# Performance work log

Measured on AMD Instinct MI355X. Metric: run time of the kernel, lower is better.

The kernel has to match this reference:

```python
"""One layer of a parallel-branch hybrid decoder trunk plus final RMSNorm.

x: (BATCH, SEQ, D_MODEL) float32 -> returns (BATCH, SEQ, D_MODEL).
Layer: h += W_out( sig(g_a) * P_a(HGRN2(n)) + sig(g_b) * P_b(FoX(n)) ), n = RMSNorm(h)
       h += ConvGLU-FFN(RMSNorm(h))
out = RMSNorm_final(h). All token mixers are causal.
"""
import jax, jax.numpy as jnp
from jax import lax
import numpy as np

D_MODEL = 1024
BATCH = 4
SEQ = 8192
DEPTH = 1

HG_HEADS = 8
HG_KEY_DIM = 128
HG_VAL_DIM = D_MODEL // HG_HEADS
HG_CHUNK = 64
FOX_HEADS = 16
FOX_HEAD_DIM = 64
FOX_BLOCK = 128
FOX_F_BIAS_INIT = 2.0
D_FF = 2816
CONV_WIDTH = 3
EPS = 1e-6

HG_QK = HG_HEADS * HG_KEY_DIM
HG_V = HG_HEADS * HG_VAL_DIM
FOX_W = FOX_HEADS * FOX_HEAD_DIM
SPLITS = (HG_QK, HG_QK, HG_V, HG_V, FOX_W, FOX_W, FOX_W, FOX_HEADS, D_MODEL, D_MODEL)
D_IN = sum(SPLITS)


def rms_norm(x, g):
    xf = x.astype(jnp.float32)
    y = xf * lax.rsqrt(jnp.mean(xf * xf, axis=-1, keepdims=True) + EPS)
    return (y * g.astype(jnp.float32)).astype(x.dtype)


def hgrn2_mixer(q, f_logit, i, g, lb, g_norm):
    '''HGRN2: S_t = diag(f_t) S_{t-1} + (1 - f_t) outer i_t, o_t = S_t^T q_t, chunkwise.
    q, f_logit: (B,S,HG_QK); i, g: (B,S,HG_V); lb: (HG_QK,) lower bound of the forget gate.'''
    B, S, _ = q.shape
    n_chunks = S // HG_CHUNK
    f32 = jnp.float32
    q = jax.nn.silu(q.astype(f32))
    f = lb + (1.0 - lb) * jax.nn.sigmoid(f_logit.astype(f32))
    k = 1.0 - f
    log_f = jnp.log(f)

    def chunks(t, d):
        return t.astype(f32).reshape(B, n_chunks, HG_CHUNK, HG_HEADS, d).transpose(1, 0, 3, 2, 4)

    xs = (chunks(q, HG_KEY_DIM), chunks(k, HG_KEY_DIM), chunks(log_f, HG_KEY_DIM), chunks(i, HG_VAL_DIM))
    causal = jnp.tril(jnp.ones((HG_CHUNK, HG_CHUNK), dtype=bool))[:, :, None]

    def step(state, inp):
        qc, kc, gc, vc = inp
        b = jnp.cumsum(gc, axis=2)
        o_inter = jnp.einsum('bhtk,bhkv->bhtv', qc * jnp.exp(b), state)
        rel = b[:, :, :, None, :] - b[:, :, None, :, :]
        decay = jnp.exp(jnp.where(causal, rel, -jnp.inf))
        scores = jnp.einsum('bhtsk,bhsk->bhts', qc[:, :, :, None, :] * decay, kc)
        o_intra = jnp.einsum('bhts,bhsv->bhtv', scores, vc)
        b_end = b[:, :, -1:, :]
        state = jnp.exp(b_end[:, :, 0, :])[..., None] * state + jnp.einsum('bhsk,bhsv->bhkv', kc * jnp.exp(b_end - b), vc)
        return state, o_inter + o_intra

    state0 = jnp.zeros((B, HG_HEADS, HG_KEY_DIM, HG_VAL_DIM), f32)
    _, o = lax.scan(step, state0, xs)
    o = o.transpose(1, 0, 3, 2, 4).reshape(B, S, HG_HEADS, HG_VAL_DIM)
    o = rms_norm(o, g_norm) * jax.nn.silu(g.astype(f32)).reshape(B, S, HG_HEADS, HG_VAL_DIM)
    return o.reshape(B, S, HG_V).astype(i.dtype)


def fox_mixer(q, k, v, f_logit, f_bias):
    '''Forgetting attention: logit[t,s] = q_t.k_s/sqrt(d) + sum_{s<j<=t} log f_j, causal, 128-query blocks.'''
    B, S, _ = q.shape
    n_blocks = S // FOX_BLOCK
    f32 = jnp.float32
    q = q.reshape(B, S, FOX_HEADS, FOX_HEAD_DIM) * FOX_HEAD_DIM ** -0.5
    k = k.reshape(B, S, FOX_HEADS, FOX_HEAD_DIM)
    v = v.reshape(B, S, FOX_HEADS, FOX_HEAD_DIM)
    log_f = jax.nn.log_sigmoid(f_logit.astype(f32) + f_bias.astype(f32))
    c = jnp.cumsum(log_f, axis=1).transpose(0, 2, 1)
    q_blocks = q.reshape(B, n_blocks, FOX_BLOCK, FOX_HEADS, FOX_HEAD_DIM).transpose(1, 0, 2, 3, 4)
    c_blocks = c.reshape(B, FOX_HEADS, n_blocks, FOX_BLOCK).transpose(2, 0, 1, 3)
    key_pos = jnp.arange(S)

    def attend(args):
        blk, qb, cb = args
        logits = jnp.einsum('bqhd,bshd->bhqs', qb, k).astype(f32)
        logits = logits + (cb[..., None] - c[:, :, None, :])
        q_pos = blk * FOX_BLOCK + jnp.arange(FOX_BLOCK)
        mask = key_pos[None, :] <= q_pos[:, None]
        p = jax.nn.softmax(jnp.where(mask, logits, -jnp.inf), axis=-1)
        return jnp.einsum('bhqs,bshd->bqhd', p.astype(v.dtype), v)

    o = lax.map(attend, (jnp.arange(n_blocks), q_blocks, c_blocks))
    return o.transpose(1, 0, 2, 3, 4).reshape(B, S, FOX_W)


def conv_glu_ffn(x, w_up, conv_w, conv_b, w_down):
    '''Gated MLP with a causal depthwise conv (width 3) between up-projection and activation.'''
    S = x.shape[1]
    u = x @ w_up
    u_pad = jnp.pad(u, ((0, 0), (CONV_WIDTH - 1, 0), (0, 0)))
    acc = conv_b
    for j in range(CONV_WIDTH):
        acc = acc + conv_w[j] * u_pad[:, j:j + S]
    gate, val = jnp.split(acc, 2, axis=-1)
    return (jax.nn.gelu(gate, approximate=False) * val) @ w_down


def setup_inputs(seed: int = 0) -> dict:
    key = jax.random.key(seed)
    ks = jax.random.split(key, 16)
    f32 = jnp.float32

    def dense(k, shape, fan_in):
        return jax.random.normal(k, shape, f32) * fan_in ** -0.5

    def gain(k, shape):
        return 1.0 + 0.02 * jax.random.normal(k, shape, f32)

    return {
        'x': jax.random.normal(ks[0], (BATCH, SEQ, D_MODEL), f32),
        'norm_mix': gain(ks[1], (DEPTH, D_MODEL)),
        'w_in': dense(ks[2], (DEPTH, D_MODEL, D_IN), D_MODEL),
        'fox_f_bias': FOX_F_BIAS_INIT + 0.5 * jax.random.normal(ks[3], (DEPTH, FOX_HEADS), f32),
        'hg_lb_logits': 0.1 * jax.random.normal(ks[4], (DEPTH + 1, HG_QK), f32),
        'hg_norm': gain(ks[5], (DEPTH, HG_VAL_DIM)),
        'w_branch_a': dense(ks[6], (DEPTH, HG_V, D_MODEL), HG_V),
        'w_branch_b': dense(ks[7], (DEPTH, FOX_W, D_MODEL), FOX_W),
        'w_out': dense(ks[8], (DEPTH, D_MODEL, D_MODEL), D_MODEL),
        'norm_ffn': gain(ks[9], (DEPTH, D_MODEL)),
        'w_up': dense(ks[10], (DEPTH, D_MODEL, 2 * D_FF), D_MODEL),
        'conv_w': dense(ks[11], (DEPTH, CONV_WIDTH, 2 * D_FF), CONV_WIDTH),
        'conv_b': 0.02 * jax.random.normal(ks[12], (DEPTH, 2 * D_FF), f32),
        'w_down': dense(ks[13], (DEPTH, D_FF, D_MODEL), D_FF),
        'norm_final': gain(ks[14], (D_MODEL,)),
    }


def reference(x, norm_mix, w_in, fox_f_bias, hg_lb_logits, hg_norm, w_branch_a, w_branch_b, w_out, norm_ffn, w_up, conv_w, conv_b, w_down, norm_final):
    h = x
    lb_all = jnp.cumsum(jax.nn.softmax(hg_lb_logits.astype(jnp.float32), axis=0), axis=0)
    cuts = np.cumsum(SPLITS)[:-1].tolist()
    for layer in range(DEPTH):
        n = rms_norm(h, norm_mix[layer])
        proj = n @ w_in[layer]
        hq, hf, hi, hg, fq, fk, fv, ff, ga, gb = jnp.split(proj, cuts, axis=-1)
        o_a = hgrn2_mixer(hq, hf, hi, hg, lb_all[layer], hg_norm[layer])
        o_b = fox_mixer(fq, fk, fv, ff, fox_f_bias[layer])
        merged = jax.nn.sigmoid(ga) * (o_a @ w_branch_a[layer]) + jax.nn.sigmoid(gb) * (o_b @ w_branch_b[layer])
        h = h + merged @ w_out[layer]
        h = h + conv_glu_ffn(rms_norm(h, norm_ffn[layer]), w_up[layer], conv_w[layer], conv_b[layer], w_down[layer])
    return rms_norm(h, norm_final)
```

## Files before the change

kernel.hip:

```cpp
#include <hip/hip_runtime.h>
#include <hip/hip_cooperative_groups.h>
#include <hip/hip_runtime.h>
#include <cstdio>
#include <cstdint>
namespace pg8 {
#define PG8_LAS __attribute__((address_space(3)))
typedef unsigned short bf16_t;
typedef short bf16x8 __attribute__((ext_vector_type(8)));
typedef float f32x4 __attribute__((ext_vector_type(4)));
typedef unsigned u32x4 __attribute__((ext_vector_type(4)));
constexpr int BM = 256, BK = 64, HALF = 128, HTB = HALF * BK * 2  , STAGE_BYTES = 8 * HTB, NXCD = 8, WGM = 8;

__host__ __device__ __forceinline__ int lds_byte(int r, int c) { const int st = (r >> 4) * 2 + (c >> 5), rr = r & 15, cc = c & 31, ob = rr * 64 + cc * 2; return st * 1024 + (ob ^ (((ob >> 9) & 1) << 5)); }
__host__ __device__ __forceinline__ void stage_rc(int b, int& R, int& C) { const int st = b / 1024, sb = b % 1024, swz = sb ^ (((sb >> 9) & 1) << 5); R = (st >> 1) * 16 + swz / 64; C = (st & 1) * 32 + (swz % 64) / 2; }
__host__ __device__ __forceinline__ int perm32(int rho) { const int n = rho >> 4, i = rho & 15; return 8 * (i >> 2) + 4 * n + (i & 3); }

struct Unit { int pm, pn; };
struct Gemm { const bf16_t* A; const bf16_t* Bt; int M, N, K; size_t a_tstep; };

struct StaticOrder {
    int nM, nN, nwg, G, c;
    __host__ __device__ void init(int M, int N, int G_, int c_) { nM = M / BM; nN = N / BM; nwg = nM * nN; G = G_; c = c_; }
    __host__ __device__ bool next(int i, Unit& u) const {
        const long L = (long)i * G + c; if (L >= nwg) return false;
        int wgid = (int)L; { const int q = nwg / NXCD, r = nwg % NXCD, xcd = wgid % NXCD, off = wgid / NXCD; wgid = (xcd < r ? xcd * (q + 1) : r * (q + 1) + (xcd - r) * q) + off; }
        const int nig = WGM * nN, gid = wgid / nig, fm = gid * WGM, gsz = (nM - fm) < WGM ? (nM - fm) : WGM;
        u.pm = fm + ((wgid % nig) % gsz); u.pn = (wgid % nig) / gsz; return true;
    }
    __device__ __forceinline__ void a_ready(const Unit&) const {}
    __device__ __forceinline__ void done(const Unit&) const {}
};

__device__ __forceinline__ unsigned cvt_pk_bf16(float lo, float hi) { unsigned r; asm volatile("v_cvt_pk_bf16_f32 %0, %1, %2" : "=v"(r) : "v"(lo), "v"(hi)); return r; }
typedef float f32x2 __attribute__((ext_vector_type(2)));
__device__ __forceinline__ f32x2 gelu_pk(f32x2 v) {
    const f32x2 av = __builtin_elementwise_abs(v), d = av * 0.2316418882f + 1.0f;
    f32x2 t; t.x = __builtin_amdgcn_rcpf(d.x); t.y = __builtin_amdgcn_rcpf(d.y);
    f32x2 q = t * 0.5307027145f + (-0.7265760135f); q = q * t + 0.7107068705f; q = q * t + (-0.142248368f); q = q * t + 0.127414796f; q = q * t;
    const f32x2 s = (v * v) * (-0.72134752044f);
    f32x2 e; e.x = __builtin_amdgcn_exp2f(s.x); e.y = __builtin_amdgcn_exp2f(s.y);
    const f32x2 m = v * (q * e), r = v - m;
    f32x2 o; o.x = v.x < 0.f ? m.x : r.x; o.y = v.y < 0.f ? m.y : r.y; return o;
}

template <class Epi, class Sched, bool ALIGN_EPI = false, bool SP2 = false>
__device__ __forceinline__ void gemm_phase(PG8_LAS unsigned char* lds, const Gemm g, const Sched& S, const Epi& E) {
    const int tid = threadIdx.x, wid = __builtin_amdgcn_readfirstlane(tid >> 6), lane = tid & 63, wr = wid >> 2, wc = wid & 3, fr = lane & 15, fq = lane >> 4;
    const int K = g.K, nt = K / BK;
    unsigned voffA[2], voffB[2];
#pragma unroll
    for (int i = 0; i < 2; ++i) { int R, C; stage_rc(tid * 16 + i * 8192, R, C); const int Rb = Epi::PERM ? ((R & ~31) + perm32(R & 31)) : R;
        voffA[i] = (unsigned)(R * K + C) * 2u; voffB[i] = (unsigned)(Rb * K + C) * 2u; }
    const size_t kstep = (size_t)(BK * 2);
    const size_t hstep = (size_t)HALF * K * 2;
    const size_t tstep = 2 * hstep;
    const unsigned ldsw = (unsigned)wid * 1024u;
    const int aoff = lds_byte(wr * 64 + fr, fq * 8), boff = lds_byte(wc * 32 + fr, fq * 8);
#define PG8_SA(b, h) (((b) * 2 + (h)) * HTB)
#define PG8_SB(b, h) ((4 + (b) * 2 + (h)) * HTB)
#define PG8_STAGE(bufoff, gbase, voff) do { _Pragma("unroll") for (int _i = 0; _i < 2; ++_i) \
        __builtin_amdgcn_global_load_lds((const unsigned*)((const char*)(gbase) + (voff)[_i]), (PG8_LAS unsigned*)(lds + (bufoff) + ldsw + _i * 8192), 16, 0, 0); } while (0)
#define PG8_LDA(dst, b, h) do { _Pragma("unroll") for (int m = 0; m < 4; ++m) _Pragma("unroll") for (int k = 0; k < 2; ++k) dst[m][k] = *(const PG8_LAS bf16x8*)(lds + PG8_SA(b, h) + aoff + m * 2048 + k * 1024); } while (0)
#define PG8_LDB(dst, b, h) do { _Pragma("unroll") for (int n = 0; n < 2; ++n) _Pragma("unroll") for (int k = 0; k < 2; ++k) dst[n][k] = *(const PG8_LAS bf16x8*)(lds + PG8_SB(b, h) + boff + n * 2048 + k * 1024); } while (0)
#define PG8_MMA(ai, bj, At, Bt) do { __builtin_amdgcn_s_setprio(1); _Pragma("unroll") for (int m = 0; m < 4; ++m) _Pragma("unroll") for (int n = 0; n < 2; ++n) _Pragma("unroll") for (int k = 0; k < 2; ++k) \
        acc[ai][bj][m][n] = __builtin_amdgcn_mfma_f32_16x16x32_bf16(Bt[n][k], At[m][k], acc[ai][bj][m][n], 0, 0, 0); __builtin_amdgcn_s_setprio(0); } while (0)
#define PG8_WAIT_V(n) asm volatile("s_waitcnt vmcnt(" #n ")" ::: "memory")
#define PG8_WAIT_L(n) asm volatile("s_waitcnt lgkmcnt(" #n ")" ::: "memory")
#define PG8_BAR __builtin_amdgcn_s_barrier()
#define PG8_SCHED __builtin_amdgcn_sched_barrier(0)
    Unit cur, nxt; int ui = 0;
// ... 168 lines not shown
    o[d0]=__builtin_amdgcn_mfma_f32_32x32x16_bf16(pa0,PK(0),o[d0],0,0,0);
    o[d0]=__builtin_amdgcn_mfma_f32_32x32x16_bf16(pa1,PK(1),o[d0],0,0,0);
    o[d0]=__builtin_amdgcn_mfma_f32_32x32x16_bf16(pa2,PK(2),o[d0],0,0,0);
    o[d0]=__builtin_amdgcn_mfma_f32_32x32x16_bf16(pa3,PK(3),o[d0],0,0,0);
    #undef PK
  }
}

#ifndef ATTN_STORE16
#define ATTN_STORE16(p,v) (*(u32x4*)(p)=(v))
#endif
template<int THRL> __device__ __forceinline__ void attn_unit(int b,int h,int qb,const bf16*Q,const bf16*__restrict__ K,const bf16*__restrict__ V,bf16*O,const float*__restrict__ CLbh,char*shm){
  const int tid=threadIdx.x,lane=tid&63,r32=lane&31,hi=lane>>5; const int wid=__builtin_amdgcn_readfirstlane(tid>>6);
  const long rowbase=(long)b*SEQ; const int q0=qb*QB;
  const bf16*Qw=Q+(rowbase+q0+wid*QBLK)*DM+h*D;
  const bf16*Kh=K+rowbase*DM+h*D,*Vh=V+rowbase*DM+h*D;
  const unsigned lds0=(unsigned)(uintptr_t)shm;
  float*wsf=(float*)(shm+LDS_WS)+wid*64;
  const bf16*ksrc=Kh+(long)lane*DM+wid*8;
  const bf16*vsrc=Vh+(long)(16*(wid&3)+(lane>>2))*DM+(wid>>2)*32+(lane&3)*8;
  const unsigned kdst=lds0+LDS_K+wid*1024, vdst=lds0+LDS_V+wid*1024;
  #define DMA_K(t,slot) glds16(ksrc+(long)(t)*KVBLK*DM,(unsigned)__builtin_amdgcn_readfirstlane(kdst+(slot)))
  #define DMA_V(t,slot) glds16(vsrc+(long)(t)*KVBLK*DM,(unsigned)__builtin_amdgcn_readfirstlane(vdst+(slot)))
  const int vb0=(int)(lds0+LDS_V)+((lane>>4)&1)*32+(lane&3)*8+(4*hi+((lane&15)>>2))*64;
  const char*Kbase=shm+LDS_K; bf16x8 kf[8];
  const lds_cptr shm3=(lds_cptr)shm; const lds_cptr kp0=shm3+LDS_K+hi*1024+r32*16; const lds_cptr vp0=shm3+LDS_V+((lane>>4)&1)*32+(lane&3)*8+(4*hi+((lane&15)>>2))*64;
  const int NT=(q0+QB)/KVBLK;
  { const float cref=CLbh[q0+QB-1]; unsigned long long*cbw=(unsigned long long*)(shm+LDS_CB);
    for(int i_=tid;i_<q0+QB;i_+=NW*64){ const float v_=cref-CLbh[i_]; const unsigned b1_=cvtpk_s(v_,0.f)&0xffffu; const float r1_=v_-__uint_as_float(b1_<<16);
      const unsigned b2_=cvtpk_s(r1_,0.f)&0xffffu; const float r2_=r1_-__uint_as_float(b2_<<16); const unsigned b3_=cvtpk_s(r2_,0.f)&0xffffu;
      cbw[i_]=(unsigned long long)(b1_|(b2_<<16))|((unsigned long long)b3_<<32); }
    asm volatile("s_waitcnt vmcnt(0) lgkmcnt(0)\n\ts_barrier":::"memory"); }
  const lds_cptr cbp0=(lds_cptr)shm+LDS_CB+r32*8;
  const short one_=(hi==0)?(short)0x3f80:(short)0; const bf16x8 ones=(bf16x8){one_,one_,one_,0,0,0,0,0};
  #define BLD(t,k) ({ const s16x4 lo_=*(const __attribute__((address_space(3))) s16x4*)(cbp0+(t)*512+(k)*256); (bf16x8){lo_[0],lo_[1],lo_[2],lo_[3],0,0,0,0}; })
  DMA_K(0,0);DMA_V(0,0);DMA_K(1,SLOTB);
  bf16x8 qr[4];
  #pragma unroll
  for(int d0=0;d0<4;++d0)qr[d0]=*reinterpret_cast<const bf16x8*>(&Qw[(long)r32*DM+d0*16+hi*8]);
  float mhat=0.f,l_reg=0.f;f32x16 o[2];o[0]=f32x16{};o[1]=f32x16{};f32x16 negm=f32x16{};asm volatile("":"+v"(negm));
  const int qrel=wid*QBLK+r32;
  #define CMASK(P0,P1,t) do{int jb_=(t)-(NT-4); if(jb_>=0)cmask(P0,P1,jb_,qrel,hi);}while(0)
  bool resc=false;
  #define START(P0,P1) do{ const float rm=rowmax(P0,P1); resc=false; \
    { const float dl=rm; mhat=fadd_s(mhat,dl); \
      _Pragma("unroll") for(int r=0;r<16;++r){P0[r]=fsub_s(P0[r],dl);P1[r]=fsub_s(P1[r],dl);} \
      _Pragma("unroll") for(int r=0;r<16;++r)negm[r]=-mhat; asm volatile("":"+v"(negm)); } \
// ... 54 lines not shown
    KRD(GL,1); GAPB(o[1]=__builtin_amdgcn_mfma_f32_32x32x16_bf16(PAF(1),VFR(5),o[1],0,0,0), C0,12); \
    KRD(GL,2); GAPB(o[0]=__builtin_amdgcn_mfma_f32_32x32x16_bf16(PAF(2),VFR(2),o[0],0,0,0), C1,0); \
    KRD(GL,3); GAPB(o[1]=__builtin_amdgcn_mfma_f32_32x32x16_bf16(PAF(2),VFR(6),o[1],0,0,0), C1,4); \
    GAPB(o[0]=__builtin_amdgcn_mfma_f32_32x32x16_bf16(PAF(3),VFR(3),o[0],0,0,0), C1,8); \
    GAPB(o[1]=__builtin_amdgcn_mfma_f32_32x32x16_bf16(PAF(3),VFR(7),o[1],0,0,0), C1,12); \
    }while(0)
  int t=1;
  #undef CMASK
  #define CMASK(P0,P1,t) do{}while(0)
  for(;t+5<NT;t+=2){
    STEP(pB0,pB1,pA0,pA1,t,true,true,true);     WAIT_BAR(2); RESC(); ROT();
    STEP(pA0,pA1,pB0,pB1,t+1,true,true,true);   WAIT_BAR(2); RESC(); ROT();
  }
  #undef CMASK
  #define CMASK(P0,P1,t) do{int jb_=(t)-(NT-4); if(jb_>=0)cmask(P0,P1,jb_,qrel,hi);}while(0)
  #define ENDW(tt) do{ if((tt)+3<NT){WAIT_BAR(2);} else if((tt)+2<NT){WAIT_BAR(1);} else {WAIT_BAR(0);} }while(0)
  for(;t+1<NT;t+=2){
    STEP(pB0,pB1,pA0,pA1,t,(t+3<NT),(t+1<NT),(t+1<NT));       ENDW(t);   RESC(); ROT();
    STEP(pA0,pA1,pB0,pB1,t+1,(t+4<NT),(t+2<NT),(t+2<NT));     ENDW(t+1); RESC(); ROT();
  }
  STEP(pB0,pB1,pA0,pA1,NT-1,false,false,false); RESC();
  { float sacc=pB0[0]+pB0[1]; _Pragma("unroll") for(int r=2;r<16;++r)sacc+=pB0[r]; _Pragma("unroll") for(int r=0;r<16;++r)sacc+=pB1[r]; l_reg+=sacc;
    pw0=(u32x4){PKW(pB0,0),PKW(pB0,2),PKW(pB0,4),PKW(pB0,6)};pw1=(u32x4){PKW(pB0,8),PKW(pB0,10),PKW(pB0,12),PKW(pB0,14)};pw2=(u32x4){PKW(pB1,0),PKW(pB1,2),PKW(pB1,4),PKW(pB1,6)};pw3=(u32x4){PKW(pB1,8),PKW(pB1,10),PKW(pB1,12),PKW(pB1,14)};
    SBAR(); pv(o,vb0+sl_cur,PAF(0),PAF(1),PAF(2),PAF(3)); }
  #undef PKW
  #undef PAF
  #undef VFR
  #undef PIN
  #undef MX3
  #undef GAPA
  #undef GAPB
  #undef EX
  #undef VRD
  #undef KRD
  #undef STEP
  #undef ENDW
  {auto rr=__builtin_amdgcn_permlane32_swap(__float_as_uint(l_reg),__float_as_uint(l_reg),false,false);l_reg=__uint_as_float(rr[0])+__uint_as_float(rr[1]);}
  if(hi==0)wsf[32+r32]=l_reg;asm volatile("s_waitcnt lgkmcnt(0)":::"memory");
  float rli[16];
  #pragma unroll
  for(int r=0;r<16;++r)rli[r]=__builtin_amdgcn_rcpf(wsf[32+crow(r,hi)]);
  bf16*Ow=O+(rowbase+q0+wid*QBLK)*DM+h*D;
  { bf16*stg=(bf16*)(shm+LDS_OST)+wid*2048;
    #pragma unroll
    for(int r=0;r<16;++r){const int orow=crow(r,hi);
      #pragma unroll
      for(int d0=0;d0<2;++d0)stg[orow*64+d0*32+r32]=__float2bfloat16(o[d0][r]*rli[r]);}
// ... 21 lines not shown
};
template<class Sched,int THRL=8> __device__ __forceinline__ void attn_phase(char*lds,const AttnTensors&T,const Sched&S){
  AttnUnit u;
  for(int i=0;S.next(i,u);++i){ S.a_ready(u); attn_unit<THRL>(u.bh/NHEAD,u.bh%NHEAD,u.qb,T.Q,T.K,T.V,T.O,T.CL+(long)u.bh*SEQ,lds); S.done(u); }
}
#undef SBAR
#undef WAIT_BAR
}
namespace cg = cooperative_groups;
#define LAS __attribute__((address_space(3)))
typedef unsigned short bf16;
typedef unsigned v4u __attribute__((ext_vector_type(4)));
typedef unsigned v2u __attribute__((ext_vector_type(2)));
typedef float f32x4 __attribute__((ext_vector_type(4)));
typedef float f32x16 __attribute__((ext_vector_type(16)));
typedef short bf16x8 __attribute__((ext_vector_type(8)));
typedef short s16x4 __attribute__((ext_vector_type(4)));

constexpr int NWAVES = 8, NTHR = 512;
constexpr int BATCH = 4, SEQ = 8192, D = 1024, M = BATCH * SEQ;
constexpr int DIN = 9232, DFF = 2816, NUP = 2 * DFF;
constexpr float EPS = 1e-6f, LOG2E = 1.4426950408889634f;
constexpr size_t MiB = 1u << 20;
constexpr size_t WS_SS1 = 0, WS_SS2 = 128 * 1024, WS_LBV = 256 * 1024;
constexpr size_t WS_FLOG = 1 * MiB, WS_CL = 3 * MiB, WS_DK = 5 * MiB;
constexpr size_t WS_WIN = 8 * MiB, WS_WA = 26 * MiB, WS_WB = 28 * MiB, WS_WO = 30 * MiB, WS_WUP = 32 * MiB, WS_WDN = 43 * MiB;
constexpr size_t WS_SLOT0 = 52 * MiB, SLOT = 64 * MiB;
constexpr size_t WS_END = WS_SLOT0 + 7 * SLOT;
constexpr int RING_BYTES = 131072, HALO_OFF = RING_BYTES, MISC_OFF = RING_BYTES + 8192, LDS_BYTES = 151552;
constexpr int UP_TM = 254, UP_NM = 130;
static_assert(attn_body::ATTN_LDS_BYTES <= LDS_BYTES, "attention LDS");

#define LDS_WAIT() asm volatile("s_waitcnt lgkmcnt(0)" ::: "memory")
__device__ __forceinline__ unsigned f2bf(float f) { unsigned u = __builtin_bit_cast(unsigned, f); return (u + 0x7fffu + ((u >> 16) & 1u)) >> 16; }
__device__ __forceinline__ unsigned pk2(float lo, float hi) { return pg8::cvt_pk_bf16(lo, hi); }
__device__ __forceinline__ float bf2f(unsigned short v) { return __builtin_bit_cast(float, (unsigned)v << 16); }
__device__ __forceinline__ float bflo(unsigned w) { return __builtin_bit_cast(float, w << 16); }
__device__ __forceinline__ float bfhi(unsigned w) { return __builtin_bit_cast(float, w & 0xffff0000u); }
__device__ __forceinline__ float wave_sum(float v) {
#pragma unroll
    for (int o = 1; o < 64; o <<= 1) v += __shfl_xor(v, o);
    return v;
}
__device__ __forceinline__ float fexp(float x) { return __builtin_amdgcn_exp2f(x * LOG2E); }
__device__ __forceinline__ float flog(float x) { return __builtin_amdgcn_logf(x) * 0.6931471805599453f; }
__device__ __forceinline__ float fsigmoid(float x) { return __builtin_amdgcn_rcpf(1.0f + fexp(-x)); }
__device__ __forceinline__ int crow(int r, int hi) { return (r & 3) + 8 * (r >> 2) + 4 * hi; }

__device__ __forceinline__ void transpose_item(const float* W, int ldw, bf16* WT, int Kd, int k0, int n0, int dst_row0, LAS float* scr, int lane) {
#pragma unroll 8
    for (int i = 0; i < 32; ++i) { const int kk = 2 * i + (lane >> 5); scr[kk * 33 + (lane & 31)] = W[(size_t)(k0 + kk) * ldw + n0 + (lane & 31)]; }
    LDS_WAIT(); asm volatile("" ::: "memory");
    const int c = lane & 7;
#pragma unroll
    for (int j = 0; j < 4; ++j) { const int n = (lane >> 3) + 8 * j; const LAS float* s = scr + (8 * c) * 33 + n;
        v4u o; o.x = pk2(s[0 * 33], s[1 * 33]); o.y = pk2(s[2 * 33], s[3 * 33]); o.z = pk2(s[4 * 33], s[5 * 33]); o.w = pk2(s[6 * 33], s[7 * 33]);
        *(v4u*)(WT + (size_t)(dst_row0 + n) * Kd + k0 + 8 * c) = o; }
    LDS_WAIT(); asm volatile("" ::: "memory");
}

struct Ptrs {
    const float *x, *norm_mix, *w_in, *fbias, *lblog, *hg_norm, *w_a, *w_b, *w_o, *norm_ffn, *w_up, *conv_w, *conv_b, *w_dn, *norm_final;
    float* out; unsigned char* ws;
};

__device__ __forceinline__ void p0_prologue(LAS unsigned char* lds, const Ptrs& P, int G) {
    const int tid = threadIdx.x, lane = tid & 63, wave = tid >> 6;
    const int gw = blockIdx.x * NWAVES + wave, NGW = G * NWAVES;
    unsigned char* ws = P.ws;
    bf16* Wt_in = (bf16*)(ws + WS_WIN);
    {
        LAS float* scr = (LAS float*)(lds + wave * 16384);
        constexpr int I0 = 16 * 224, I1 = 16 * 64, I2 = 16 * 32, I5 = 16 * 176, I6 = 44 * 32;
        constexpr int NIT = I0 + I1 + 3 * I2 + I5 + I6;
        for (int it = gw; it < NIT; it += NGW) {
            int r = it;
            if (r < I0) { const int kb = r / 224, nb = r % 224; transpose_item(P.w_in, DIN, Wt_in, D, 64 * kb, 32 * nb, 32 * nb, scr, lane); continue; } r -= I0;
            if (r < I1) { const int kb = r / 64, nb = r % 64; transpose_item(P.w_in + 7184, DIN, Wt_in, D, 64 * kb, 32 * nb, 7168 + 32 * nb, scr, lane); continue; } r -= I1;
            if (r < I2) { const int kb = r / 32, nb = r % 32; transpose_item(P.w_a, D, (bf16*)(ws + WS_WA), D, 64 * kb, 32 * nb, 32 * nb, scr, lane); continue; } r -= I2;
            if (r < I2) { const int kb = r / 32, nb = r % 32; transpose_item(P.w_b, D, (bf16*)(ws + WS_WB), D, 64 * kb, 32 * nb, 32 * nb, scr, lane); continue; } r -= I2;
            if (r < I2) { const int kb = r / 32, nb = r % 32; transpose_item(P.w_o, D, (bf16*)(ws + WS_WO), D, 64 * kb, 32 * nb, 32 * nb, scr, lane); continue; } r -= I2;
            if (r < I5) { const int kb = r / 176, nb = r % 176; const int n0 = 32 * nb; const int nn = n0 < DFF ? n0 : n0 - DFF;
                const int dst = 256 * (nn / 128) + (nn % 128) + (n0 < DFF ? 0 : 128);
                transpose_item(P.w_up, NUP, (bf16*)(ws + WS_WUP), D, 64 * kb, n0, dst, scr, lane); continue; } r -= I5;
            { const int kb = r / 32, nb = r % 32; transpose_item(P.w_dn, D, (bf16*)(ws + WS_WDN), DFF, 64 * kb, 32 * nb, 32 * nb, scr, lane); }
        }
    }
    { float* ss = (float*)(ws + WS_SS1); for (int i = blockIdx.x * NTHR + tid; i < 2 * M; i += G * NTHR) ss[i] = 0.f; }
    if (blockIdx.x == 0) { float* lbv = (float*)(ws + WS_LBV); for (int k = tid; k < 1024; k += NTHR) lbv[k] = fsigmoid(P.lblog[k] - P.lblog[1024 + k]); }
    __syncthreads();
// ... 25 lines not shown
#pragma unroll
                for (int q = 0; q < 4; ++q) { const f32x4 w = wr[q]; acc[4 * q] += xv * w.x; acc[4 * q + 1] += xv * w.y; acc[4 * q + 2] += xv * w.z; acc[4 * q + 3] += xv * w.w; } }
        }
        float a8[8], a4[4], a2[2], a1;
        { const bool up = lane & 32;
#pragma unroll
          for (int i = 0; i < 8; ++i) { const float mine = up ? acc[i + 8] : acc[i], oth = up ? acc[i] : acc[i + 8]; a8[i] = mine + __shfl_xor(oth, 32); } }
        { const bool up = lane & 16;
#pragma unroll
          for (int i = 0; i < 4; ++i) { const float mine = up ? a8[i + 4] : a8[i], oth = up ? a8[i] : a8[i + 4]; a4[i] = mine + __shfl_xor(oth, 16); } }
        { const bool up = lane & 8;
#pragma unroll
          for (int i = 0; i < 2; ++i) { const float mine = up ? a4[i + 2] : a4[i], oth = up ? a4[i] : a4[i + 2]; a2[i] = mine + __shfl_xor(oth, 8); } }
        { const bool up = lane & 4; const float mine = up ? a2[1] : a2[0], oth = up ? a2[0] : a2[1]; a1 = mine + __shfl_xor(oth, 4); }
        a1 += __shfl_xor(a1, 2); a1 += __shfl_xor(a1, 1);
        const float z = a1 + fb;
        const float ls = fminf(z, 0.f) - log1pf(expf(-fabsf(z)));
        if ((lane & 3) == 0) FLOG[(size_t)m * 16 + (lane >> 2)] = ls;
    }
}

__device__ __forceinline__ void p1_cscan(LAS unsigned char* lds, const Ptrs& P) {
    if (blockIdx.x >= 64) return;
    const int tid = threadIdx.x, lane = tid & 63, wave = tid >> 6;
    const int s = blockIdx.x, b = s >> 4, h = s & 15;
    const float* fl = (const float*)(P.ws + WS_FLOG) + (size_t)b * SEQ * 16 + h;
    float v[16]; float run = 0.f;
#pragma unroll
    for (int j = 0; j < 16; ++j) { run += fl[(size_t)(16 * tid + j) * 16]; v[j] = run; }
    float tot = run;
#pragma unroll
    for (int o = 1; o < 64; o <<= 1) { const float t = __shfl_up(tot, o); if (lane >= o) tot += t; }
    LAS float* wsum = (LAS float*)(lds + MISC_OFF);
    if (lane == 63) wsum[wave] = tot;
    __syncthreads();
    float base = 0.f;
#pragma unroll
    for (int w = 0; w < 8; ++w) if (w < wave) base += wsum[w];
    const float pre = base + tot - run;
    float* cl = (float*)(P.ws + WS_CL) + (size_t)s * SEQ + 16 * tid;
#pragma unroll
    for (int j = 0; j < 16; ++j) cl[j] = (pre + v[j]) * LOG2E;
    __syncthreads();
}

using pg8::Unit; using pg8::HALF; using pg8::BM;
struct EpiProj {
// ... 144 lines not shown
                }
            }
        }
    }
};

__device__ __forceinline__ void hgrn_load_cumsum(const bf16* pf, float (&lf)[16], float (&bl)[16]) {
#pragma unroll
    for (int j = 0; j < 16; ++j) lf[j] = bf2f(pf[(size_t)j * D]);
    float run = 0.f;
#pragma unroll
    for (int j = 0; j < 16; ++j) { run += lf[j]; bl[j] = run; }
}
__device__ __forceinline__ void hgrn_vt_store(const bf16* pv, LAS bf16* VT, int k, int part) {
    unsigned short vv[16];
#pragma unroll
    for (int j = 0; j < 16; ++j) vv[j] = pv[(size_t)j * D];
    v4u w0, w1;
    w0.x = vv[0] | ((unsigned)vv[1] << 16); w0.y = vv[2] | ((unsigned)vv[3] << 16); w0.z = vv[4] | ((unsigned)vv[5] << 16); w0.w = vv[6] | ((unsigned)vv[7] << 16);
    w1.x = vv[8] | ((unsigned)vv[9] << 16); w1.y = vv[10] | ((unsigned)vv[11] << 16); w1.z = vv[12] | ((unsigned)vv[13] << 16); w1.w = vv[14] | ((unsigned)vv[15] << 16);
    *(LAS v4u*)(VT + k * 72 + 16 * part) = w0; *(LAS v4u*)(VT + k * 72 + 16 * part + 8) = w1;
}
__device__ __forceinline__ void hgrn_pass_a(LAS unsigned char* lds, const bf16* HLF, const bf16* HI, bf16* LS, float* DK, int G) {
    const int tid = threadIdx.x, lane = tid & 63, wave = tid >> 6, k = tid & 127, part = tid >> 7;
    LAS bf16* KT = (LAS bf16*)lds;
    LAS bf16* VT = (LAS bf16*)(lds + 18432);
    LAS float* SM = (LAS float*)(lds + 36864);
    for (int u = blockIdx.x; u < 4096; u += G) {
        const int bh = u >> 7, c = u & 127, b = bh >> 3, h = bh & 7;
        const size_t rowbase = (size_t)b * SEQ + c * 64 + 16 * part;
        float lf[16], bl[16];
        hgrn_load_cumsum(HLF + rowbase * D + h * 128 + k, lf, bl);
        SM[part * 128 + k] = bl[15];
        hgrn_vt_store(HI + rowbase * D + h * 128 + k, VT, k, part);
        __syncthreads();
        const float s0 = SM[k], s1 = SM[128 + k], s2 = SM[256 + k], s3 = SM[384 + k];
        const float tot = (s0 + s1) + (s2 + s3);
        const float pre = (part > 0 ? s0 : 0.f) + (part > 1 ? s1 : 0.f) + (part > 2 ? s2 : 0.f);
        unsigned pw[8];
#pragma unroll
        for (int j = 0; j < 16; j += 2) {
            const float k0 = (1.f - fexp(lf[j])) * fexp(tot - (pre + bl[j])), k1 = (1.f - fexp(lf[j + 1])) * fexp(tot - (pre + bl[j + 1]));
            pw[j >> 1] = pk2(k0, k1);
        }
        *(LAS v4u*)(KT + k * 72 + 16 * part) = (v4u){pw[0], pw[1], pw[2], pw[3]}; *(LAS v4u*)(KT + k * 72 + 16 * part + 8) = (v4u){pw[4], pw[5], pw[6], pw[7]};
        if (part == 0) DK[(size_t)u * 128 + k] = fexp(tot);
        __syncthreads();
        const int r = lane & 31, hh = lane >> 5, vi = wave >> 1;
#pragma unroll
        for (int q = 0; q < 2; ++q) {
            const int kj = 2 * (wave & 1) + q; f32x16 acc = {};
#pragma unroll
            for (int ks = 0; ks < 4; ++ks) {
                const bf16x8 a = *(const LAS bf16x8*)(VT + (32 * vi + r) * 72 + 16 * ks + 8 * hh);
                const bf16x8 bb = *(const LAS bf16x8*)(KT + (32 * kj + r) * 72 + 16 * ks + 8 * hh);
                acc = __builtin_amdgcn_mfma_f32_32x32x16_bf16(a, bb, acc, 0, 0, 0);
            }
            bf16* dst = LS + (size_t)u * 16384 + (32 * vi) * 128 + 32 * kj + r;
#pragma unroll
            for (int i = 0; i < 16; ++i) dst[crow(i, hh) * 128] = (bf16)f2bf(acc[i]);
        }
        __syncthreads();
    }
}
__device__ __forceinline__ void hgrn_pass_b(unsigned* LS32, const float* DK, int G) {
    const int gt = blockIdx.x * NTHR + threadIdx.x, NG = G * NTHR;
    for (int p = gt; p < 32 * 8192; p += NG) {
        const int bh = p >> 13, e2 = p & 8191, k = 2 * (e2 & 63);
        unsigned* ls = LS32 + (size_t)bh * 128 * 8192 + e2;
        const float* dk = DK + (size_t)bh * 128 * 128 + k;
        float s0 = 0.f, s1 = 0.f;
        for (int c0 = 0; c0 < 128; c0 += 8) {
            unsigned w[8]; float d0[8], d1[8];
#pragma unroll
            for (int i = 0; i < 8; ++i) { w[i] = ls[(size_t)(c0 + i) * 8192]; const float2 d = *(const float2*)(dk + (size_t)(c0 + i) * 128); d0[i] = d.x; d1[i] = d.y; }
#pragma unroll
            for (int i = 0; i < 8; ++i) { ls[(size_t)(c0 + i) * 8192] = pk2(s0, s1); s0 = d0[i] * s0 + bflo(w[i]); s1 = d1[i] * s1 + bfhi(w[i]); }
        }
    }
}
__device__ __forceinline__ void hgrn_pass_c(LAS unsigned char* lds, bf16* HQ, const bf16* HLF, const bf16* HI, const bf16* HG, const bf16* LS, const float* gnorm, int G) {
    const int tid = threadIdx.x, lane = tid & 63, wave = tid >> 6, k = tid & 127, part = tid >> 7;
    LAS bf16* QT = (LAS bf16*)lds;
    LAS bf16* KT2 = (LAS bf16*)(lds + 17408);
    LAS bf16* VT = (LAS bf16*)(lds + 34816);
    LAS float* OL = (LAS float*)(lds + 53248);
    LAS float* SM = (LAS float*)(lds + 87040);
    for (int u = blockIdx.x; u < 4096; u += G) {
        const int bh = u >> 7, c = u & 127, b = bh >> 3, h = bh & 7;
        const size_t row0 = (size_t)b * SEQ + c * 64, rowbase = row0 + 16 * part;
        float lf[16], bl[16];
        hgrn_load_cumsum(HLF + rowbase * D + h * 128 + k, lf, bl);
        SM[part * 128 + k] = bl[15];
        hgrn_vt_store(HI + rowbase * D + h * 128 + k, VT, k, part);
        float qs[16];
        { const bf16* pq = HQ + rowbase * D + h * 128 + k;
#pragma unroll
          for (int j = 0; j < 16; ++j) qs[j] = bf2f(pq[(size_t)j * D]); }
        __syncthreads();
        const float s0 = SM[k], s1 = SM[128 + k], s2 = SM[256 + k];
        const float pre = (part > 0 ? s0 : 0.f) + (part > 1 ? s1 : 0.f) + (part > 2 ? s2 : 0.f);
#pragma unroll
        for (int j = 0; j < 16; ++j) {
            const float bb = pre + bl[j];
            QT[(16 * part + j) * 136 + k] = (bf16)f2bf(qs[j] * fexp(bb));
// ... 48 lines not shown
        __syncthreads();
        {
            const int t = tid >> 3, vp = tid & 7;
            f32x4 ov[4]; float ss = 0.f;
#pragma unroll
            for (int q = 0; q < 4; ++q) { ov[q] = *(const LAS f32x4*)(OL + t * 132 + 16 * vp + 4 * q); ss += (ov[q][0] * ov[q][0] + ov[q][1] * ov[q][1]) + (ov[q][2] * ov[q][2] + ov[q][3] * ov[q][3]); }
            ss += __shfl_xor(ss, 1); ss += __shfl_xor(ss, 2); ss += __shfl_xor(ss, 4);
            const float rstd = 1.0f / sqrtf(ss * (1.f / 128.f) + EPS);
            const size_t off = (row0 + t) * D + h * 128 + 16 * vp;
            const v4u g0 = *(const v4u*)(HG + off), g1 = *(const v4u*)(HG + off + 8);
            const f32x4* gn = (const f32x4*)(gnorm + 16 * vp);
            const f32x4 n0 = gn[0], n1 = gn[1], n2 = gn[2], n3 = gn[3];
            v4u w0, w1;
            w0.x = pk2(ov[0][0] * rstd * n0[0] * bflo(g0.x), ov[0][1] * rstd * n0[1] * bfhi(g0.x)); w0.y = pk2(ov[0][2] * rstd * n0[2] * bflo(g0.y), ov[0][3] * rstd * n0[3] * bfhi(g0.y));
            w0.z = pk2(ov[1][0] * rstd * n1[0] * bflo(g0.z), ov[1][1] * rstd * n1[1] * bfhi(g0.z)); w0.w = pk2(ov[1][2] * rstd * n1[2] * bflo(g0.w), ov[1][3] * rstd * n1[3] * bfhi(g0.w));
            w1.x = pk2(ov[2][0] * rstd * n2[0] * bflo(g1.x), ov[2][1] * rstd * n2[1] * bfhi(g1.x)); w1.y = pk2(ov[2][2] * rstd * n2[2] * bflo(g1.y), ov[2][3] * rstd * n2[3] * bfhi(g1.y));
            w1.z = pk2(ov[3][0] * rstd * n3[0] * bflo(g1.z), ov[3][1] * rstd * n3[1] * bfhi(g1.z)); w1.w = pk2(ov[3][2] * rstd * n3[2] * bflo(g1.w), ov[3][3] * rstd * n3[3] * bfhi(g1.w));
            *(v4u*)(HQ + off) = w0; *(v4u*)(HQ + off + 8) = w1;
        }
        __syncthreads();
    }
}
__device__ __forceinline__ void final_norm(float* out, const float* ss2, const float* g, int G) {
    const int tid = threadIdx.x, lane = tid & 63, wave = tid >> 6;
    const int gw = blockIdx.x * NWAVES + wave, NGW = G * NWAVES;
    f32x4 gm[4];
#pragma unroll
    for (int j = 0; j < 4; ++j) gm[j] = ((const f32x4*)g)[lane + 64 * j];
    for (int m = gw; m < M; m += NGW) {
        f32x4* xr = (f32x4*)(out + (size_t)m * D) + lane;
        const float rstd = 1.0f / sqrtf(ss2[m] * (1.f / D) + EPS);
#pragma unroll
        for (int j = 0; j < 4; ++j) xr[64 * j] = xr[64 * j] * rstd * gm[j];
    }
}

struct Args { const float* in[15]; float* out; unsigned char* ws; int ph_lo, ph_hi; };
#ifndef NOPH0
#define NOPH0 0
#endif
#ifndef NOPH1
#define NOPH1 0
#endif
#ifndef NOPH2
#define NOPH2 0
#endif
#ifndef NOPH3
#define NOPH3 0
#endif
#ifndef NOPH4
#define NOPH4 0
#endif
#ifndef NOPH5
#define NOPH5 0
#endif
#ifndef NOPH6
#define NOPH6 0
// ... 16 lines not shown
#ifndef NOPH12
#define NOPH12 0
#endif
constexpr int N_PHASES = 13;
#ifndef MK_ONE_LAUNCH
#define MK_ONE_LAUNCH 1
#endif

__global__ void __launch_bounds__(NTHR, 2) hybrid_fwd(Args args) {
    extern __shared__ __attribute__((aligned(16))) unsigned char lds_raw[];
    LAS unsigned char* lds = (LAS unsigned char*)lds_raw;
    const int G = gridDim.x;
    Ptrs P;
    P.x = args.in[0]; P.norm_mix = args.in[1]; P.w_in = args.in[2]; P.fbias = args.in[3]; P.lblog = args.in[4]; P.hg_norm = args.in[5];
    P.w_a = args.in[6]; P.w_b = args.in[7]; P.w_o = args.in[8]; P.norm_ffn = args.in[9]; P.w_up = args.in[10]; P.conv_w = args.in[11]; P.conv_b = args.in[12];
    P.w_dn = args.in[13]; P.norm_final = args.in[14]; P.out = args.out; P.ws = args.ws;
    unsigned char* ws = args.ws;
    bf16* Wt_in = (bf16*)(ws + WS_WIN);
    bf16* S0 = (bf16*)(ws + WS_SLOT0); bf16* S1 = (bf16*)(ws + WS_SLOT0 + SLOT); bf16* S2 = (bf16*)(ws + WS_SLOT0 + 2 * SLOT); bf16* S3 = (bf16*)(ws + WS_SLOT0 + 3 * SLOT);
    bf16* S4 = (bf16*)(ws + WS_SLOT0 + 4 * SLOT); bf16* S5 = (bf16*)(ws + WS_SLOT0 + 5 * SLOT); bf16* S6 = (bf16*)(ws + WS_SLOT0 + 6 * SLOT); bf16* D0 = (bf16*)args.out;
    float* SS1 = (float*)(ws + WS_SS1); float* SS2 = (float*)(ws + WS_SS2);
    const int lo = args.ph_lo, hi = args.ph_hi;
#define IN(k) (lo <= (k) && (k) < hi)
#define SEAM(k) do { if (IN(k) && IN((k) + 1)) { cg::this_grid().sync(); } } while (0)

    if (IN(0) && !NOPH0) { p0_prologue(lds, P, G); }
    SEAM(0);
    if (IN(1) && !NOPH1) {
        p1_cscan(lds, P);
        pg8::Gemm g{S0, Wt_in + (size_t)4096 * D, M, 3072, D, 0}; pg8::StaticOrder S; S.init(M, 3072, G, (int)blockIdx.x);
        EpiProj E{S1, S2, S3, S3, 0, 0, 0, 0, attn_body::C2, nullptr};
        pg8::gemm_phase<EpiProj, pg8::StaticOrder, true, true>(lds, g, S, E);
    }
    SEAM(1);
    if (IN(2) && !NOPH2) {
        const attn_body::AttnTensors AT{(const attn_body::bf16*)S1, (const attn_body::bf16*)S2, (const attn_body::bf16*)S3, (attn_body::bf16*)S1, (const float*)(ws + WS_CL)};
        const attn_body::StaticOrder S(G, (int)blockIdx.x);
        attn_body::attn_phase<attn_body::StaticOrder>((char*)lds_raw, AT, S);
    }
    if (IN(3) && !NOPH3) {
        pg8::Gemm g{S0, Wt_in, M, 4096, D, 0}; pg8::StaticOrder S; S.init(M, 4096, G, (int)blockIdx.x);
        EpiProj E{S4, S5, S6, D0, 1, 2, 0, 1, 1.f, (const float*)(ws + WS_LBV)};
        pg8::gemm_phase<EpiProj, pg8::StaticOrder, true, true>(lds, g, S, E);
    }
    SEAM(3);
    if (IN(4) && !NOPH4) hgrn_pass_a(lds, S5, S6, S2, (float*)(ws + WS_DK), G);
    SEAM(4);
// ... 32 lines not shown
    if (IN(11) && !NOPH11) {
        pg8::Gemm g{S1, (const bf16*)(ws + WS_WDN), M, D, DFF, 0}; pg8::StaticOrder S; S.init(M, D, G, (int)blockIdx.x);
        EpiRes E{P.out, P.out, nullptr, nullptr, SS2};
        pg8::gemm_phase<EpiRes, pg8::StaticOrder, true, true>(lds, g, S, E);
    }
    SEAM(11);
    if (IN(12) && !NOPH12) final_norm(P.out, SS2, P.norm_final, G);
#undef IN
#undef SEAM
}

extern "C" void kernel_launch(void* const* d_in, const int* in_sizes, int n_in, void* d_out, int out_size, void* d_ws, size_t ws_size, hipStream_t stream) {
    static int grid = 0;
    if (grid == 0) {
        if (n_in != 15 || in_sizes[0] != M * D || out_size != M * D || ws_size < WS_END) { fprintf(stderr, "kernel_launch: unexpected shapes / workspace (%d inputs, in0 %d, out %d, ws %zu < %zu)\n", n_in, n_in > 0 ? in_sizes[0] : -1, out_size, ws_size, (size_t)WS_END); grid = -1; return; }
        int dev = 0, cus = 0, per_cu = 0;
        if (hipGetDevice(&dev) != hipSuccess || hipDeviceGetAttribute(&cus, hipDeviceAttributeMultiprocessorCount, dev) != hipSuccess) { grid = -1; return; }
        if (hipFuncSetAttribute((const void*)hybrid_fwd, hipFuncAttributeMaxDynamicSharedMemorySize, LDS_BYTES) != hipSuccess) { fprintf(stderr, "kernel_launch: hipFuncSetAttribute failed\n"); grid = -1; return; }
        if (hipOccupancyMaxActiveBlocksPerMultiprocessor(&per_cu, (const void*)hybrid_fwd, NTHR, LDS_BYTES) != hipSuccess || per_cu < 1) per_cu = 1;
        (void)hipGetLastError();
        grid = cus;
    }
    if (grid < 0) return;
    Args a{};
    for (int i = 0; i < 15; ++i) a.in[i] = (const float*)d_in[i];
    a.out = (float*)d_out; a.ws = (unsigned char*)d_ws;
#if MK_ONE_LAUNCH
    a.ph_lo = 0; a.ph_hi = N_PHASES;
    void* kargs[] = {&a};
    hipError_t e = hipLaunchCooperativeKernel((const void*)hybrid_fwd, dim3(grid), dim3(NTHR), kargs, LDS_BYTES, stream);
    if (e != hipSuccess) fprintf(stderr, "cooperative launch failed: %s (grid %d)\n", hipGetErrorString(e), grid);
#else
    for (int p = 0; p < N_PHASES; ++p) { a.ph_lo = p; a.ph_hi = p + 1; hipLaunchKernelGGL(hybrid_fwd, dim3(grid), dim3(NTHR), LDS_BYTES, stream, a); }
#endif
}
```

Before: 3.114 ms.

## Replace cooperative grid sync with hierarchical per-XCD atomic barrier

Replaces cg::this_grid().sync() at most phase seams with a custom two-level barrier. Blocks first count arrivals per XCD, then one representative per XCD arrives at a top-level counter, with spin waits bounded by a timeout. The barrier workspace is zeroed with hipMemsetAsync on every launch. It also adds asm barriers on threadIdx.x to steer register allocation and drops a precomputed LDS offset. The intent is to cut grid-wide synchronization latency across the many phases, at the cost of hand-written memory-ordering logic and an extra memset per call.

```diff
diff --git a/kernel.hip b/kernel.hip
--- a/kernel.hip
+++ b/kernel.hip
@@ -45,7 +45,8 @@
 
 template <class Epi, class Sched, bool ALIGN_EPI = false, bool SP2 = false>
 __device__ __forceinline__ void gemm_phase(PG8_LAS unsigned char* lds, const Gemm g, const Sched& S, const Epi& E) {
-    const int tid = threadIdx.x, wid = __builtin_amdgcn_readfirstlane(tid >> 6), lane = tid & 63, wr = wid >> 2, wc = wid & 3, fr = lane & 15, fq = lane >> 4;
+    int tid_ = threadIdx.x; asm volatile("" : "+v"(tid_));
+    const int tid = tid_, wid = __builtin_amdgcn_readfirstlane(tid >> 6), lane = tid & 63, wr = wid >> 2, wc = wid & 3, fr = lane & 15, fq = lane >> 4;
     const int K = g.K, nt = K / BK;
     unsigned voffA[2], voffB[2];
 #pragma unroll
@@ -260,7 +261,6 @@
   const unsigned kdst=lds0+LDS_K+wid*1024, vdst=lds0+LDS_V+wid*1024;
   #define DMA_K(t,slot) glds16(ksrc+(long)(t)*KVBLK*DM,(unsigned)__builtin_amdgcn_readfirstlane(kdst+(slot)))
   #define DMA_V(t,slot) glds16(vsrc+(long)(t)*KVBLK*DM,(unsigned)__builtin_amdgcn_readfirstlane(vdst+(slot)))
-  const int vb0=(int)(lds0+LDS_V)+((lane>>4)&1)*32+(lane&3)*8+(4*hi+((lane&15)>>2))*64;
   const char*Kbase=shm+LDS_K; bf16x8 kf[8];
   const lds_cptr shm3=(lds_cptr)shm; const lds_cptr kp0=shm3+LDS_K+hi*1024+r32*16; const lds_cptr vp0=shm3+LDS_V+((lane>>4)&1)*32+(lane&3)*8+(4*hi+((lane&15)>>2))*64;
   const int NT=(q0+QB)/KVBLK;
@@ -361,7 +361,7 @@
   STEP(pB0,pB1,pA0,pA1,NT-1,false,false,false); RESC();
   { float sacc=pB0[0]+pB0[1]; _Pragma("unroll") for(int r=2;r<16;++r)sacc+=pB0[r]; _Pragma("unroll") for(int r=0;r<16;++r)sacc+=pB1[r]; l_reg+=sacc;
     pw0=(u32x4){PKW(pB0,0),PKW(pB0,2),PKW(pB0,4),PKW(pB0,6)};pw1=(u32x4){PKW(pB0,8),PKW(pB0,10),PKW(pB0,12),PKW(pB0,14)};pw2=(u32x4){PKW(pB1,0),PKW(pB1,2),PKW(pB1,4),PKW(pB1,6)};pw3=(u32x4){PKW(pB1,8),PKW(pB1,10),PKW(pB1,12),PKW(pB1,14)};
-    SBAR(); pv(o,vb0+sl_cur,PAF(0),PAF(1),PAF(2),PAF(3)); }
+    SBAR(); pv(o,(int)(lds0+LDS_V)+((lane>>4)&1)*32+(lane&3)*8+(4*hi+((lane&15)>>2))*64+sl_cur,PAF(0),PAF(1),PAF(2),PAF(3)); }
   #undef PKW
   #undef PAF
   #undef VFR
@@ -429,12 +429,12 @@
 constexpr int DIN = 9232, DFF = 2816, NUP = 2 * DFF;
 constexpr float EPS = 1e-6f, LOG2E = 1.4426950408889634f;
 constexpr size_t MiB = 1u << 20;
-constexpr size_t WS_SS1 = 0, WS_SS2 = 128 * 1024, WS_LBV = 256 * 1024;
+constexpr size_t WS_SS1 = 0, WS_SS2 = 128 * 1024, WS_LBV = 256 * 1024, WS_BAR = 512 * 1024, BAR_BYTES = 16384;
 constexpr size_t WS_FLOG = 1 * MiB, WS_CL = 3 * MiB, WS_DK = 5 * MiB;
 constexpr size_t WS_WIN = 8 * MiB, WS_WA = 26 * MiB, WS_WB = 28 * MiB, WS_WO = 30 * MiB, WS_WUP = 32 * MiB, WS_WDN = 43 * MiB;
 constexpr size_t WS_SLOT0 = 52 * MiB, SLOT = 64 * MiB;
 constexpr size_t WS_END = WS_SLOT0 + 7 * SLOT;
-constexpr int RING_BYTES = 131072, HALO_OFF = RING_BYTES, MISC_OFF = RING_BYTES + 8192, LDS_BYTES = 151552;
+constexpr int RING_BYTES = 131072, HALO_OFF = RING_BYTES, MISC_OFF = RING_BYTES + 8192, LDS_BYTES = 151552, BARW_OFF = LDS_BYTES - 64;
 constexpr int UP_TM = 254, UP_NM = 130;
 static_assert(attn_body::ATTN_LDS_BYTES <= LDS_BYTES, "attention LDS");
 
@@ -472,7 +472,7 @@
 };
 
 __device__ __forceinline__ void p0_prologue(LAS unsigned char* lds, const Ptrs& P, int G) {
-    const int tid = threadIdx.x, lane = tid & 63, wave = tid >> 6;
+    int tid_ = threadIdx.x; asm volatile("" : "+v"(tid_)); const int tid = tid_, lane = tid & 63, wave = tid >> 6;
     const int gw = blockIdx.x * NWAVES + wave, NGW = G * NWAVES;
     unsigned char* ws = P.ws;
     bf16* Wt_in = (bf16*)(ws + WS_WIN);
@@ -544,7 +544,7 @@
 
 __device__ __forceinline__ void p1_cscan(LAS unsigned char* lds, const Ptrs& P) {
     if (blockIdx.x >= 64) return;
-    const int tid = threadIdx.x, lane = tid & 63, wave = tid >> 6;
+    int tid_ = threadIdx.x; asm volatile("" : "+v"(tid_)); const int tid = tid_, lane = tid & 63, wave = tid >> 6;
     const int s = blockIdx.x, b = s >> 4, h = s & 15;
     const float* fl = (const float*)(P.ws + WS_FLOG) + (size_t)b * SEQ * 16 + h;
     float v[16]; float run = 0.f;
@@ -735,7 +735,7 @@
     *(LAS v4u*)(VT + k * 72 + 16 * part) = w0; *(LAS v4u*)(VT + k * 72 + 16 * part + 8) = w1;
 }
 __device__ __forceinline__ void hgrn_pass_a(LAS unsigned char* lds, const bf16* HLF, const bf16* HI, bf16* LS, float* DK, int G) {
-    const int tid = threadIdx.x, lane = tid & 63, wave = tid >> 6, k = tid & 127, part = tid >> 7;
+    int tid_ = threadIdx.x; asm volatile("" : "+v"(tid_)); const int tid = tid_, lane = tid & 63, wave = tid >> 6, k = tid & 127, part = tid >> 7;
     LAS bf16* KT = (LAS bf16*)lds;
     LAS bf16* VT = (LAS bf16*)(lds + 18432);
     LAS float* SM = (LAS float*)(lds + 36864);
@@ -777,7 +777,7 @@
     }
 }
 __device__ __forceinline__ void hgrn_pass_b(unsigned* LS32, const float* DK, int G) {
-    const int gt = blockIdx.x * NTHR + threadIdx.x, NG = G * NTHR;
+    int tid_ = threadIdx.x; asm volatile("" : "+v"(tid_)); const int gt = blockIdx.x * NTHR + tid_, NG = G * NTHR;
     for (int p = gt; p < 32 * 8192; p += NG) {
         const int bh = p >> 13, e2 = p & 8191, k = 2 * (e2 & 63);
         unsigned* ls = LS32 + (size_t)bh * 128 * 8192 + e2;
@@ -793,7 +793,7 @@
     }
 }
 __device__ __forceinline__ void hgrn_pass_c(LAS unsigned char* lds, bf16* HQ, const bf16* HLF, const bf16* HI, const bf16* HG, const bf16* LS, const float* gnorm, int G) {
-    const int tid = threadIdx.x, lane = tid & 63, wave = tid >> 6, k = tid & 127, part = tid >> 7;
+    int tid_ = threadIdx.x; asm volatile("" : "+v"(tid_)); const int tid = tid_, lane = tid & 63, wave = tid >> 6, k = tid & 127, part = tid >> 7;
     LAS bf16* QT = (LAS bf16*)lds;
     LAS bf16* KT2 = (LAS bf16*)(lds + 17408);
     LAS bf16* VT = (LAS bf16*)(lds + 34816);
@@ -888,7 +888,7 @@
     }
 }
 __device__ __forceinline__ void final_norm(float* out, const float* ss2, const float* g, int G) {
-    const int tid = threadIdx.x, lane = tid & 63, wave = tid >> 6;
+    int tid_ = threadIdx.x; asm volatile("" : "+v"(tid_)); const int tid = tid_, lane = tid & 63, wave = tid >> 6;
     const int gw = blockIdx.x * NWAVES + wave, NGW = G * NWAVES;
     f32x4 gm[4];
 #pragma unroll
@@ -899,6 +899,74 @@
 #pragma unroll
         for (int j = 0; j < 4; ++j) xr[64 * j] = xr[64 * j] * rstd * gm[j];
     }
+}
+
+#define XB_TMO      128
+#define XB_XCNT(j)  (256  + 64 * (j))
+#define XB_XSUB(j)  (1280 + 64 * (j))
+#define XB_XGEN(j)  (2304 + 64 * (j))
+#define XB_TOP      3328
+#define XB_TOPGEN   3392
+#define XCD_BAR_WORDS 3456
+#define XB_SPIN_CAP (1u << 18)
+
+__device__ __forceinline__ unsigned xb_ld(unsigned* p)              { return __hip_atomic_load(p, __ATOMIC_RELAXED, __HIP_MEMORY_SCOPE_AGENT); }
+__device__ __forceinline__ unsigned xb_add(unsigned* p, unsigned v) { return __hip_atomic_fetch_add(p, v, __ATOMIC_RELAXED, __HIP_MEMORY_SCOPE_AGENT); }
+__device__ __forceinline__ unsigned xb_xcc_id() { return (unsigned)__builtin_amdgcn_s_getreg((3 << 11) | 20) & 0xFu; }
+#define XB_SPIN(cond, bar) do { unsigned _sp = 0; while (cond) { __builtin_amdgcn_s_sleep(1); \
+    if ((++_sp & 255u) == 0u) { if (xb_ld(&(bar)[XB_TMO])) break; if (_sp > XB_SPIN_CAP) { atomicAdd(&(bar)[XB_TMO], 1u); break; } } } } while (0)
+
+struct XcdBarrier {
+    unsigned* bar; unsigned x;
+    volatile LAS unsigned* st;
+};
+
+__device__ __forceinline__ XcdBarrier xcd_barrier_post(unsigned* bar, volatile LAS unsigned* st) {
+    XcdBarrier b; b.bar = bar; b.x = xb_xcc_id(); b.st = st;
+    if (threadIdx.x == 0) (void)xb_add(&bar[XB_XCNT(b.x)], 1u);
+    return b;
+}
+__device__ __forceinline__ void xcd_barrier_complete(unsigned* bar, unsigned x, unsigned& nloc, unsigned& nx) {
+    const unsigned G = gridDim.x * gridDim.y * gridDim.z;
+    unsigned sum, cnt, mine, sp = 0u;
+    for (;;) {
+        sum = 0u; cnt = 0u; mine = 0u;
+#pragma unroll
+        for (unsigned j = 0; j < 16; ++j) { const unsigned c = xb_ld(&bar[XB_XCNT(j)]); sum += c; cnt += (c > 0u) ? 1u : 0u; mine = (j == x) ? c : mine; }
+        if (sum == G) break;
+        __builtin_amdgcn_s_sleep(1);
+        if ((++sp & 255u) == 0u) { if (xb_ld(&bar[XB_TMO])) break; if (sp > XB_SPIN_CAP) { atomicAdd(&bar[XB_TMO], 1u); break; } }
+    }
+    nloc = mine > 0u ? mine : 1u; nx = cnt > 0u ? cnt : 1u;
+}
+
+__device__ __forceinline__ void xcd_barrier(const XcdBarrier& b) {
+    asm volatile("s_waitcnt vmcnt(0)" ::: "memory");
+    __syncthreads();
+    if (threadIdx.x == 0) {
+        unsigned* bar = b.bar;
+        __builtin_amdgcn_s_waitcnt(0);
+        unsigned nloc = b.st[0], nx = b.st[1];
+        if (nloc == 0u) { xcd_barrier_complete(bar, b.x, nloc, nx); b.st[0] = nloc; b.st[1] = nx; }
+        const unsigned old = xb_add(&bar[XB_XSUB(b.x)], 1u);
+        const unsigned gen = old / nloc;
+        if (old + 1u == (gen + 1u) * nloc) {
+            __builtin_amdgcn_fence(__ATOMIC_RELEASE, "agent");
+            asm volatile("s_waitcnt vmcnt(0)" ::: "memory");
+            const unsigned og = xb_add(&bar[XB_TOP], 1u);
+            const unsigned tg = og / nx;
+            if (og + 1u == (tg + 1u) * nx) xb_add(&bar[XB_TOPGEN], 1u);
+            else XB_SPIN(xb_ld(&bar[XB_TOPGEN]) == tg, bar);
+            __builtin_amdgcn_fence(__ATOMIC_ACQUIRE, "agent");
+            xb_add(&bar[XB_XGEN(b.x)], 1u);
+            asm volatile("s_waitcnt vmcnt(0)" ::: "memory");
+        } else {
+            XB_SPIN(xb_ld(&bar[XB_XGEN(b.x)]) == gen, bar);
+            __builtin_amdgcn_fence(__ATOMIC_ACQUIRE, "agent");
+            asm volatile("s_waitcnt vmcnt(0)" ::: "memory");
+        }
+    }
+    __syncthreads();
 }
 
 struct Args { const float* in[15]; float* out; unsigned char* ws; int ph_lo, ph_hi; };
@@ -961,7 +1029,11 @@
     float* SS1 = (float*)(ws + WS_SS1); float* SS2 = (float*)(ws + WS_SS2);
     const int lo = args.ph_lo, hi = args.ph_hi;
 #define IN(k) (lo <= (k) && (k) < hi)
-#define SEAM(k) do { if (IN(k) && IN((k) + 1)) { cg::this_grid().sync(); } } while (0)
+    {   volatile LAS unsigned* barw = (volatile LAS unsigned*)(lds + BARW_OFF);
+        if (threadIdx.x < 2) barw[threadIdx.x] = 0u;
+        __syncthreads();
+        if (hi - lo > 1) (void)xcd_barrier_post((unsigned*)(ws + WS_BAR), barw); }
+#define SEAM(k) do { if (IN(k) && IN((k) + 1)) { if ((k) == 0) cg::this_grid().sync(); else { XcdBarrier b_; b_.bar = (unsigned*)(args.ws + WS_BAR); b_.x = xb_xcc_id(); b_.st = (volatile LAS unsigned*)(lds + BARW_OFF); xcd_barrier(b_); } } } while (0)
 
     if (IN(0) && !NOPH0) { p0_prologue(lds, P, G); }
     SEAM(0);
@@ -1040,6 +1112,7 @@
         grid = cus;
     }
     if (grid < 0) return;
+    if (hipMemsetAsync((char*)d_ws + WS_BAR, 0, BAR_BYTES, stream) != hipSuccess) { fprintf(stderr, "kernel_launch: memset failed\n"); return; }
     Args a{};
     for (int i = 0; i < 15; ++i) a.in[i] = (const float*)d_in[i];
     a.out = (float*)d_out; a.ws = (unsigned char*)d_ws;
```

Result: faster. 2.912 ms (-6.5%).
